# Performance work log

Measured on AMD Instinct MI355X. Metric: run time of the kernel, lower is better.

The kernel has to match this reference:

```python
"""Hybrid bidirectional encoder trunk: DEPTH post-norm (DeepNorm) layers, each with
a parallel-branch token mixer (short gated conv | GQA with qk-RMSNorm and 2-D axial
rotary | FNet-style grouped 2-D Fourier mixing) merged by per-channel sigmoid gates,
followed by a ConvGLU channel mixer. The same parameters serve two request groups.

Inputs:  x_prompt (BATCH, SEQ, D_MODEL), x_sample (DEC_BATCH, DEC_SEQ, D_MODEL),
         per-layer weights stacked on a leading DEPTH axis.
Outputs: (y_prompt (BATCH, SEQ, D_MODEL), y_sample (DEC_BATCH, DEC_SEQ, D_MODEL)).
"""
import jax, jax.numpy as jnp
from jax import lax

D_MODEL = 2048
BATCH = 1
SEQ = 8192
DEPTH = 4
DEC_BATCH = 1
DEC_SEQ = 16384

GRID_W = 64
D_CONV = 512
CONV_WIDTH = 3
N_HEADS = 8
N_KV_HEADS = 2
HEAD_DIM = 128
D_ATTN = N_HEADS * HEAD_DIM
D_KV = N_KV_HEADS * HEAD_DIM
Q_BLOCK = 128
ROPE_THETA = 10000.0
N_FOURIER_GROUPS = 4
FOURIER_GROUP = 128
D_FOURIER = N_FOURIER_GROUPS * FOURIER_GROUP
N_BRANCHES = 3
D_IN = 3 * D_CONV + D_ATTN + 2 * D_KV + D_FOURIER + N_BRANCHES * D_MODEL
D_FF = 5632
LN_EPS = 1e-5
QK_EPS = 1e-6
DEEPNORM_ALPHA = (2 * DEPTH) ** 0.25
DEEPNORM_BETA = (8 * DEPTH) ** -0.25


def _split_points():
    sizes = [D_CONV, D_CONV, D_CONV, D_ATTN, D_KV, D_KV, D_FOURIER]
    pts, acc = [], 0
    for s in sizes:
        acc += s
        pts.append(acc)
    return pts


def layer_norm(x, g, b):
    xf = x.astype(jnp.float32)
    mu = jnp.mean(xf, axis=-1, keepdims=True)
    xc = xf - mu
    var = jnp.mean(xc * xc, axis=-1, keepdims=True)
    y = xc * lax.rsqrt(var + LN_EPS) * g.astype(jnp.float32) + b.astype(jnp.float32)
    return y.astype(x.dtype)


def rms_norm(x, g):
    xf = x.astype(jnp.float32)
    y = xf * lax.rsqrt(jnp.mean(xf * xf, axis=-1, keepdims=True) + QK_EPS) * g.astype(jnp.float32)
    return y.astype(x.dtype)


def dwconv3(x, w):
    xp = jnp.pad(x, ((0, 0), (1, 1), (0, 0)))
    return xp[:, :-2] * w[0] + xp[:, 1:-1] * w[1] + xp[:, 2:] * w[2]


def axial_rope_tables(seq_len, dtype):
    rows = seq_len // GRID_W
    row = jnp.repeat(jnp.arange(rows, dtype=jnp.float32), GRID_W)
    col = jnp.tile(jnp.arange(GRID_W, dtype=jnp.float32), rows)
    half = HEAD_DIM // 2
    inv_freq = ROPE_THETA ** (-jnp.arange(0, half, 2, dtype=jnp.float32) / half)
    ang = jnp.stack([row[:, None] * inv_freq, col[:, None] * inv_freq], axis=1)
    ang = ang[:, None, :, None, :]
    return jnp.cos(ang).astype(dtype), jnp.sin(ang).astype(dtype)


def apply_axial_rope(x, cos, sin):
    shp = x.shape
    xr = x.reshape(shp[:-1] + (2, 2, HEAD_DIM // 4))
    rot = jnp.stack([-xr[..., 1, :], xr[..., 0, :]], axis=-2)
    return (xr * cos + rot * sin).reshape(shp)


def block_attention(q, k, v):
    b, s = q.shape[0], q.shape[1]
    n_blk = s // Q_BLOCK
    grp = N_HEADS // N_KV_HEADS
    qb = (q * (HEAD_DIM ** -0.5)).reshape(b, n_blk, Q_BLOCK, N_KV_HEADS, grp, HEAD_DIM)
    qb = qb.transpose(1, 0, 2, 3, 4, 5)

    def one_block(qblk):
        sc = jnp.einsum('bqkgd,bskd->bkgqs', qblk, k, preferred_element_type=jnp.float32)
        p = jax.nn.softmax(sc, axis=-1).astype(v.dtype)
        return jnp.einsum('bkgqs,bskd->bqkgd', p, v)

    ob = lax.map(one_block, qb)
    return ob.transpose(1, 0, 2, 3, 4, 5).reshape(b, s, D_ATTN)


def token_mixer(x, w_in, conv_w, q_gain, k_gain, w_conv_out, w_attn_out, w_fourier_out, w_o, cos, sin):
    b, s, _ = x.shape
    u = x @ w_in
    cb, cc, cx, q, k, v, f, g = jnp.split(u, _split_points(), axis=-1)
    y_a = (cb * dwconv3(cc * cx, conv_w)) @ w_conv_out
    q = apply_axial_rope(rms_norm(q.reshape(b, s, N_HEADS, HEAD_DIM), q_gain), cos, sin)
    k = apply_axial_rope(rms_norm(k.reshape(b, s, N_KV_HEADS, HEAD_DIM), k_gain), cos, sin)
    v = v.reshape(b, s, N_KV_HEADS, HEAD_DIM)
    y_b = block_attention(q, k, v) @ w_attn_out
    ff = f.reshape(b, s, N_FOURIER_GROUPS, FOURIER_GROUP).astype(jnp.float32)
    fr = jnp.fft.fft2(ff, axes=(1, 3), norm='ortho').real.astype(x.dtype).reshape(b, s, D_FOURIER)
    y_c = fr @ w_fourier_out
    gates = jax.nn.sigmoid(g.astype(jnp.float32)).astype(x.dtype).reshape(b, s, N_BRANCHES, D_MODEL)
    merged = gates[:, :, 0] * y_a + gates[:, :, 1] * y_b + gates[:, :, 2] * y_c
    return merged @ w_o


def channel_mixer(x, w_up, ffn_conv_w, w_down):
    hg, hv = jnp.split(x @ w_up, 2, axis=-1)
    h = jax.nn.silu(dwconv3(hg, ffn_conv_w)) * hv
    return h @ w_down


def trunk(x, w_in, conv_w, q_gain, k_gain, w_conv_out, w_attn_out, w_fourier_out, w_o,
          ln1_g, ln1_b, w_up, ffn_conv_w, w_down, ln2_g, ln2_b):
    cos, sin = axial_rope_tables(x.shape[1], x.dtype)
    for l in range(DEPTH):
        t = token_mixer(x, w_in[l], conv_w[l], q_gain[l], k_gain[l], w_conv_out[l],
                        w_attn_out[l], w_fourier_out[l], w_o[l], cos, sin)
        x = layer_norm(DEEPNORM_ALPHA * x + t, ln1_g[l], ln1_b[l])
        c = channel_mixer(x, w_up[l], ffn_conv_w[l], w_down[l])
        x = layer_norm(DEEPNORM_ALPHA * x + c, ln2_g[l], ln2_b[l])
    return x


def _normal(k, shape, scale):
    return jax.random.normal(k, shape, jnp.float32) * scale


def setup_inputs(seed: int = 0) -> dict:
    key = jax.random.key(seed)
    ks = jax.random.split(key, 20)
    L = DEPTH
    return {
        'x_prompt': _normal(ks[0], (BATCH, SEQ, D_MODEL), 1.0),
        'x_sample': _normal(ks[1], (DEC_BATCH, DEC_SEQ, D_MODEL), 1.0),
        'w_in': _normal(ks[2], (L, D_MODEL, D_IN), D_MODEL ** -0.5),
        'conv_w': _normal(ks[3], (L, CONV_WIDTH, D_CONV), CONV_WIDTH ** -0.5),
        'q_gain': 1.0 + _normal(ks[4], (L, HEAD_DIM), 0.02),
        'k_gain': 1.0 + _normal(ks[5], (L, HEAD_DIM), 0.02),
        'w_conv_out': _normal(ks[6], (L, D_CONV, D_MODEL), D_CONV ** -0.5),
        'w_attn_out': _normal(ks[7], (L, D_ATTN, D_MODEL), D_ATTN ** -0.5),
        'w_fourier_out': _normal(ks[8], (L, D_FOURIER, D_MODEL), D_FOURIER ** -0.5),
        'w_o': _normal(ks[9], (L, D_MODEL, D_MODEL), DEEPNORM_BETA * D_MODEL ** -0.5),
        'ln1_g': 1.0 + _normal(ks[10], (L, D_MODEL), 0.02),
        'ln1_b': _normal(ks[11], (L, D_MODEL), 0.02),
        'w_up': _normal(ks[12], (L, D_MODEL, 2 * D_FF), D_MODEL ** -0.5),
        'ffn_conv_w': _normal(ks[13], (L, CONV_WIDTH, D_FF), CONV_WIDTH ** -0.5),
        'w_down': _normal(ks[14], (L, D_FF, D_MODEL), DEEPNORM_BETA * D_FF ** -0.5),
        'ln2_g': 1.0 + _normal(ks[15], (L, D_MODEL), 0.02),
        'ln2_b': _normal(ks[16], (L, D_MODEL), 0.02),
    }


def reference(x_prompt, x_sample, w_in, conv_w, q_gain, k_gain, w_conv_out, w_attn_out,
              w_fourier_out, w_o, ln1_g, ln1_b, w_up, ffn_conv_w, w_down, ln2_g, ln2_b):
    y_prompt = trunk(x_prompt, w_in, conv_w, q_gain, k_gain, w_conv_out, w_attn_out,
                     w_fourier_out, w_o, ln1_g, ln1_b, w_up, ffn_conv_w, w_down, ln2_g, ln2_b)
    y_sample = trunk(x_sample, w_in, conv_w, q_gain, k_gain, w_conv_out, w_attn_out,
                     w_fourier_out, w_o, ln1_g, ln1_b, w_up, ffn_conv_w, w_down, ln2_g, ln2_b)
    return (y_prompt, y_sample)
```

## Files before the change

kernel.hip:

```cpp
#include <hip/hip_runtime.h>
#include <cstdio>
#include <cstdint>
#define MK_PER_PHASE_DEFAULT 0
#define DUP_MASK 0
namespace pg8 {
#define PG8_LAS __attribute__((address_space(3)))
typedef unsigned short bf16_t;
typedef short bf16x8 __attribute__((ext_vector_type(8)));
typedef float f32x4 __attribute__((ext_vector_type(4)));
typedef unsigned u32x4 __attribute__((ext_vector_type(4)));
constexpr int BM = 256, BK = 64, HALF = 128, HTB = HALF * BK * 2  , STAGE_BYTES = 8 * HTB, NXCD = 8, WGM = 8;

__host__ __device__ __forceinline__ int lds_byte(int r, int c) { const int st = (r >> 4) * 2 + (c >> 5), rr = r & 15, cc = c & 31, ob = rr * 64 + cc * 2; return st * 1024 + (ob ^ (((ob >> 9) & 1) << 5)); }
__host__ __device__ __forceinline__ void stage_rc(int b, int& R, int& C) { const int st = b / 1024, sb = b % 1024, swz = sb ^ (((sb >> 9) & 1) << 5); R = (st >> 1) * 16 + swz / 64; C = (st & 1) * 32 + (swz % 64) / 2; }
__host__ __device__ __forceinline__ int perm32(int rho) { const int n = rho >> 4, i = rho & 15; return 8 * (i >> 2) + 4 * n + (i & 3); }

struct Unit { int pm, pn; };
struct Gemm { const bf16_t* A; const bf16_t* Bt; int M, N, K; };

struct StaticOrder {
    int nM, nN, nwg, G, c;
    __host__ __device__ void init(int M, int N, int G_, int c_) { nM = M / BM; nN = N / BM; nwg = nM * nN; G = G_; c = c_; }
    __host__ __device__ bool next(int i, Unit& u) const {
        const long L = (long)i * G + c; if (L >= nwg) return false;
// ... 18 lines not shown
        const bool gate = u.pn >= gate_tile0;
#pragma unroll
        for (int ai = 0; ai < 2; ++ai)
#pragma unroll
            for (int m = 0; m < 4; ++m) { bf16_t* rowp = O + (size_t)(row0 + ai * HALF + m * 16) * ldc + col0;
#pragma unroll
                for (int bj = 0; bj < 2; ++bj) { f32x4 v0 = acc[ai][bj][m][0], v1 = acc[ai][bj][m][1];
                    if (gate) {
#pragma unroll
                        for (int j = 0; j < 4; ++j) { v0[j] = sigmoid_f(v0[j]); v1[j] = sigmoid_f(v1[j]); } }
                    u32x4 w; w.x = cvt_pk_bf16(v0[0], v0[1]); w.y = cvt_pk_bf16(v0[2], v0[3]); w.z = cvt_pk_bf16(v1[0], v1[1]); w.w = cvt_pk_bf16(v1[2], v1[3]);
                    *(u32x4*)(rowp + bj * HALF) = w;
#if defined(PROBE_DUP_STORE)
                    asm volatile("" : "+v"(w) :: "memory"); *(u32x4*)(rowp + bj * HALF) = w;
#endif
                    } }
    }
};
template <int MODE> struct EpiMerge {
    static constexpr bool PERM = true, AFTER_DRAIN = false;
    bf16_t* MG; int ldc; const bf16_t* G; int ldg;
    __device__ __forceinline__ void operator()(const f32x4 (&acc)[2][2][4][2], const Unit& u, int wr, int wc, int fr, int fq) const {
        const int row0 = u.pm * BM + wr * 64 + fr, col0 = u.pn * BM + wc * 32 + 8 * fq;
#pragma unroll
        for (int ai = 0; ai < 2; ++ai)
#pragma unroll
            for (int m = 0; m < 4; ++m) { const size_t row = (size_t)(row0 + ai * HALF + m * 16); bf16_t* rowp = MG + row * ldc + col0; const bf16_t* gp = G + row * ldg + col0;
#pragma unroll
                for (int bj = 0; bj < 2; ++bj) { const f32x4 a0 = acc[ai][bj][m][0], a1 = acc[ai][bj][m][1];
                    const u32x4 g = *(const u32x4*)(gp + bj * HALF);
                    float r[8] = {bf_lo(g.x) * a0[0], bf_hi(g.x) * a0[1], bf_lo(g.y) * a0[2], bf_hi(g.y) * a0[3], bf_lo(g.z) * a1[0], bf_hi(g.z) * a1[1], bf_lo(g.w) * a1[2], bf_hi(g.w) * a1[3]};
                    if (MODE) { const u32x4 p = *(const u32x4*)(rowp + bj * HALF);
                        r[0] += bf_lo(p.x); r[1] += bf_hi(p.x); r[2] += bf_lo(p.y); r[3] += bf_hi(p.y); r[4] += bf_lo(p.z); r[5] += bf_hi(p.z); r[6] += bf_lo(p.w); r[7] += bf_hi(p.w); }
                    u32x4 w; w.x = cvt_pk_bf16(r[0], r[1]); w.y = cvt_pk_bf16(r[2], r[3]); w.z = cvt_pk_bf16(r[4], r[5]); w.w = cvt_pk_bf16(r[6], r[7]);
                    *(u32x4*)(rowp + bj * HALF) = w; }
                asm volatile("" ::: "memory"); }
    }
};
struct EpiResid {
    static constexpr bool PERM = false, AFTER_DRAIN = false;
    const float* baseP; const float* baseS; int split_pm; float* out; int ldc; float alpha;
    __device__ __forceinline__ void operator()(const f32x4 (&acc)[2][2][4][2], const Unit& u, int wr, int wc, int fr, int fq) const {
        const int row0 = u.pm * BM + wr * 64 + fr, col0 = u.pn * BM + wc * 32 + 4 * fq;
        const float* base = (u.pm < split_pm) ? baseP : baseS;
#pragma unroll
        for (int ai = 0; ai < 2; ++ai)
#pragma unroll
            for (int m = 0; m < 4; ++m) { const size_t off = (size_t)(row0 + ai * HALF + m * 16) * ldc + col0;
#pragma unroll
                for (int bj = 0; bj < 2; ++bj)
#pragma unroll
                    for (int n = 0; n < 2; ++n) { const f32x4 b = *(const f32x4*)(base + off + bj * HALF + n * 16); *(f32x4*)(out + off + bj * HALF + n * 16) = b * alpha + acc[ai][bj][m][n]; }
                asm volatile("" ::: "memory"); }
    }
};

template <class Epi, class Sched, bool ALIGN_EPI = false, bool SP2 = false>
__device__ __forceinline__ void gemm_phase(PG8_LAS unsigned char* lds, const Gemm g, const Sched& S, const Epi& E) {
    int tid_l = threadIdx.x; asm volatile("" : "+v"(tid_l));
    const int tid = tid_l, wid = __builtin_amdgcn_readfirstlane(tid >> 6), lane = tid & 63, wr = wid >> 2, wc = wid & 3, fr = lane & 15, fq = lane >> 4;
    const int K = g.K, nt = K / BK;
    unsigned voffA[2], voffB[2];
#pragma unroll
    for (int i = 0; i < 2; ++i) { int R, C; stage_rc(tid * 16 + i * 8192, R, C); const int Rb = Epi::PERM ? ((R & ~31) + perm32(R & 31)) : R;
        voffA[i] = (unsigned)(R * K + C) * 2u; voffB[i] = (unsigned)(Rb * K + C) * 2u; }
    const size_t kstep = (size_t)(BK * 2);
    const size_t hstep = (size_t)HALF * K * 2;
    const size_t tstep = 2 * hstep;
    const unsigned ldsw = (unsigned)wid * 1024u;
    const int aoff = lds_byte(wr * 64 + fr, fq * 8), boff = lds_byte(wc * 32 + fr, fq * 8);
#define PG8_SA(b, h) (((b) * 2 + (h)) * HTB)
#define PG8_SB(b, h) ((4 + (b) * 2 + (h)) * HTB)
#define PG8_STAGE(bufoff, gbase, voff) do { _Pragma("unroll") for (int _i = 0; _i < 2; ++_i) \
        __builtin_amdgcn_global_load_lds((const unsigned*)((const char*)(gbase) + (voff)[_i]), (PG8_LAS unsigned*)(lds + (bufoff) + ldsw + _i * 8192), 16, 0, 0); } while (0)
#define PG8_LDA(dst, b, h) do { _Pragma("unroll") for (int m = 0; m < 4; ++m) _Pragma("unroll") for (int k = 0; k < 2; ++k) dst[m][k] = *(const PG8_LAS bf16x8*)(lds + PG8_SA(b, h) + aoff + m * 2048 + k * 1024); } while (0)
#define PG8_LDB(dst, b, h) do { _Pragma("unroll") for (int n = 0; n < 2; ++n) _Pragma("unroll") for (int k = 0; k < 2; ++k) dst[n][k] = *(const PG8_LAS bf16x8*)(lds + PG8_SB(b, h) + boff + n * 2048 + k * 1024); } while (0)
#define PG8_MMA(ai, bj, At, Bt) do { __builtin_amdgcn_s_setprio(1); _Pragma("unroll") for (int m = 0; m < 4; ++m) _Pragma("unroll") for (int n = 0; n < 2; ++n) _Pragma("unroll") for (int k = 0; k < 2; ++k) \
        acc[ai][bj][m][n] = __builtin_amdgcn_mfma_f32_16x16x32_bf16(Bt[n][k], At[m][k], acc[ai][bj][m][n], 0, 0, 0); __builtin_amdgcn_s_setprio(0); } while (0)
#define PG8_WAIT_V(n) asm volatile("s_waitcnt vmcnt(" #n ")" ::: "memory")
#define PG8_WAIT_L(n) asm volatile("s_waitcnt lgkmcnt(" #n ")" ::: "memory")
#define PG8_BAR __builtin_amdgcn_s_barrier()
#define PG8_SCHED __builtin_amdgcn_sched_barrier(0)
    Unit cur, nxt; int ui = 0;
    if (!S.next(0, cur)) return;
    f32x4 acc[2][2][4][2];
#pragma unroll
    for (int a = 0; a < 2; ++a)
#pragma unroll
        for (int b = 0; b < 2; ++b)
#pragma unroll
            for (int m = 0; m < 4; ++m)
#pragma unroll
                for (int n = 0; n < 2; ++n) acc[a][b][m][n] = (f32x4){0.f, 0.f, 0.f, 0.f};
    bf16x8 At[4][2], B0[2][2], B1[2][2];
    const char* cA = (const char*)g.A + (size_t)cur.pm * tstep; const char* cB = (const char*)g.Bt + (size_t)cur.pn * tstep;
    S.a_ready(cur);
    if constexpr (SP2) {
        PG8_STAGE(PG8_SB(0, 0), cB, voffB); PG8_STAGE(PG8_SB(0, 1), cB + hstep, voffB); PG8_STAGE(PG8_SA(0, 0), cA, voffA); PG8_STAGE(PG8_SA(0, 1), cA + hstep, voffA);
        if (wr == 1) PG8_BAR;
        PG8_WAIT_V(2); PG8_BAR;
        PG8_STAGE(PG8_SB(1, 0), cB + kstep, voffB); PG8_STAGE(PG8_SA(1, 0), cA + kstep, voffA); PG8_STAGE(PG8_SB(1, 1), cB + hstep + kstep, voffB);
        PG8_WAIT_V(6); PG8_BAR;
    } else {
        PG8_STAGE(PG8_SB(0, 0), cB, voffB); PG8_STAGE(PG8_SA(0, 0), cA, voffA); PG8_STAGE(PG8_SB(0, 1), cB + hstep, voffB); PG8_STAGE(PG8_SA(0, 1), cA + hstep, voffA);
        if (wr == 1) PG8_BAR;
        PG8_WAIT_V(4); PG8_BAR;
// ... 327 lines not shown
  __syncthreads(); RESC(alB);
  finishSM(pB0, pB1, alB, l_reg, pa0, pa1, pa2, pa3); SBAR();
  pv_d0(o, vb0 + (int)SHM_V, pa0, pa1, pa2, pa3);
  if (hi == 0) li_l[r32] = l_reg; asm volatile("s_waitcnt lgkmcnt(0)" ::: "memory");
  float rli[16];
#pragma unroll
  for (int r = 0; r < 16; ++r) rli[r] = __builtin_amdgcn_rcpf(li_l[crow(r, hi)]);
  bf16* Ow = Ob + (long)(wid * QBLK) * LDO;
#pragma unroll
  for (int r = 0; r < 16; ++r) { int orow = crow(r, hi);
#pragma unroll
    for (int d0 = 0; d0 < 4; ++d0) { const unsigned w = cvtpk(o[d0][r] * rli[r], 0.f); Ow[(long)orow * LDO + d0 * 32 + r32] = (bf16)(w & 0xffffu); } }
#undef SLOAD
#undef SWRITE
#undef SWAIT
#undef RESC
}
#undef KSWZ
#undef SBAR
}

constexpr int NWAVES = 8;
#ifndef MK_PER_PHASE
#define MK_PER_PHASE MK_PER_PHASE_DEFAULT
#endif
constexpr int DM = 2048, SP = 8192, SS = 16384, M = SP + SS, DEPTH = 4;
constexpr int D_CONV = 512, D_ATTN = 1024, D_KV = 256, D_FOUR = 512, D_IN = 9728, D_FF = 5632;
constexpr int C_CB = 0, C_CC = 512, C_CX = 1024, C_Q = 1536, C_K = 2560, C_V = 2816, C_F = 3072, C_G = 3584;
constexpr float LN_EPS = 1e-5f, QK_EPS = 1e-6f;
constexpr float DN_ALPHA = 1.6817928305074290f;

constexpr size_t MiB = 1u << 20;
constexpr size_t WS_CTL = 0, CTL_ZERO_BYTES = 1 * MiB;
constexpr size_t WS_TAB = 1 * MiB;
constexpr size_t TAB_MA64 = 0, TAB_MA128 = 16384, TAB_MB = 16384 + 65536, TAB_ROPE = 16384 + 65536 + 131072;
constexpr size_t WS_WIN = 2 * MiB;
constexpr size_t WS_WCO = WS_WIN + 38 * MiB;
constexpr size_t WS_WAO = WS_WCO + 2 * MiB;
constexpr size_t WS_WFO = WS_WAO + 4 * MiB;
constexpr size_t WS_WO  = WS_WFO + 4 * MiB;
constexpr size_t WS_WUP = WS_WO + 8 * MiB;
constexpr size_t WS_WDN = WS_WUP + 44 * MiB;
constexpr size_t WS_XB  = WS_WDN + 22 * MiB;
constexpr size_t WS_T   = WS_XB + 96 * MiB;
constexpr size_t WS_U   = WS_T;
constexpr size_t WS_AIN = WS_U + 456 * MiB;
constexpr size_t WS_QR  = WS_AIN + 24 * MiB;
constexpr size_t WS_KR  = WS_QR + 48 * MiB;
constexpr size_t WS_VR  = WS_KR + 12 * MiB;
constexpr size_t WS_ATT = WS_VR + 12 * MiB;
constexpr size_t WS_F1  = WS_ATT + 48 * MiB;
constexpr size_t WS_ZC  = WS_F1 + 48 * MiB;
constexpr size_t WS_MG  = WS_ZC + 48 * MiB;
constexpr size_t WS_H   = WS_T;
constexpr size_t WS_HH  = WS_H + 528 * MiB;
constexpr size_t WS_END = WS_T + 792 * MiB;
static_assert(WS_MG + 96 * MiB == WS_END && WS_HH + 264 * MiB == WS_END, "d_ws map");
constexpr int CW_BAR = 4096;

constexpr int RING_OFF = 0, RING_BYTES = 131072;
constexpr int LDSCTL_OFF = RING_BYTES, MISC_OFF = LDSCTL_OFF + 320;
constexpr int LDS_BYTES = 147456;
static_assert(MISC_OFF + 128 <= LDS_BYTES, "LDS map");
static_assert(att::SHM_ATTN <= RING_BYTES, "attention scratch fits the ring region");

#define GAS __attribute__((address_space(1)))
#define LAS __attribute__((address_space(3)))
typedef unsigned short bf16;
typedef unsigned v4u __attribute__((ext_vector_type(4)));
typedef unsigned v2u __attribute__((ext_vector_type(2)));
typedef float f32x4 __attribute__((ext_vector_type(4)));
typedef float f32x2 __attribute__((ext_vector_type(2)));
typedef float f32x16 __attribute__((ext_vector_type(16)));
typedef short bf16x8 __attribute__((ext_vector_type(8)));
typedef GAS unsigned gu32;
#define RLX_AGENT __ATOMIC_RELAXED, __HIP_MEMORY_SCOPE_AGENT
#define LDS_WAIT() asm volatile("s_waitcnt lgkmcnt(0)" ::: "memory")
#define VM_WAIT() asm volatile("s_waitcnt vmcnt(0)" ::: "memory")
__device__ __forceinline__ unsigned f2bf(float f) { unsigned u = __builtin_bit_cast(unsigned, f); return (u + 0x7fffu + ((u >> 16) & 1u)) >> 16; }
__device__ __forceinline__ unsigned pk2(float lo, float hi) { return f2bf(lo) | (f2bf(hi) << 16); }
__device__ __forceinline__ float bfl(unsigned w) { return __builtin_bit_cast(float, w << 16); }
__device__ __forceinline__ float bfh(unsigned w) { return __builtin_bit_cast(float, w & 0xffff0000u); }
__device__ __forceinline__ void unpack8(const v4u w, float (&f)[8]) { f[0] = bfl(w.x); f[1] = bfh(w.x); f[2] = bfl(w.y); f[3] = bfh(w.y); f[4] = bfl(w.z); f[5] = bfh(w.z); f[6] = bfl(w.w); f[7] = bfh(w.w); }
__device__ __forceinline__ v4u pack8(const float (&f)[8]) { v4u w; w.x = pk2(f[0], f[1]); w.y = pk2(f[2], f[3]); w.z = pk2(f[4], f[5]); w.w = pk2(f[6], f[7]); return w; }

#define XB_TMO      128
#define XB_XCNT(j)  (256  + 64 * (j))
#define XB_XSUB(j)  (1280 + 64 * (j))
#define XB_XGEN(j)  (2304 + 64 * (j))
#define XB_TOP      3328
#define XB_TOPGEN   3392
#define XCD_BAR_WORDS 3456
#define XB_SPIN_CAP (1u << 18)

__device__ __forceinline__ unsigned xb_ld(unsigned* p)              { return __hip_atomic_load(p, __ATOMIC_RELAXED, __HIP_MEMORY_SCOPE_AGENT); }
__device__ __forceinline__ unsigned xb_add(unsigned* p, unsigned v) { return __hip_atomic_fetch_add(p, v, __ATOMIC_RELAXED, __HIP_MEMORY_SCOPE_AGENT); }
__device__ __forceinline__ unsigned xb_xcc_id() { return (unsigned)__builtin_amdgcn_s_getreg((3 << 11) | 20) & 0xFu; }
#define XB_SPIN(cond, bar) do { unsigned _sp = 0; while (cond) { __builtin_amdgcn_s_sleep(1); \
    if ((++_sp & 255u) == 0u) { if (xb_ld(&(bar)[XB_TMO])) break; if (_sp > XB_SPIN_CAP) { atomicAdd(&(bar)[XB_TMO], 1u); break; } } } } while (0)

struct XcdBarrier {
    unsigned* bar; unsigned x;
    volatile LAS unsigned* st;
};

__device__ __forceinline__ XcdBarrier xcd_barrier_post(unsigned* bar, volatile LAS unsigned* st) {
    XcdBarrier b; b.bar = bar; b.x = xb_xcc_id(); b.st = st;
    if (threadIdx.x == 0) (void)xb_add(&bar[XB_XCNT(b.x)], 1u);
    return b;
}
__device__ __forceinline__ void xcd_barrier_complete(unsigned* bar, unsigned x, unsigned& nloc, unsigned& nx) {
    const unsigned G = gridDim.x * gridDim.y * gridDim.z;
    unsigned sum, cnt, mine, sp = 0u;
    for (;;) {
        sum = 0u; cnt = 0u; mine = 0u;
#pragma unroll
// ... 6 lines not shown
}

__device__ __forceinline__ void xcd_barrier(const XcdBarrier& b) {
    asm volatile("s_waitcnt vmcnt(0)" ::: "memory");
    __syncthreads();
    if (threadIdx.x == 0) {
        unsigned* bar = b.bar;
        __builtin_amdgcn_s_waitcnt(0);
        unsigned nloc = b.st[0], nx = b.st[1];
        if (nloc == 0u) { xcd_barrier_complete(bar, b.x, nloc, nx); b.st[0] = nloc; b.st[1] = nx; }
        const unsigned old = xb_add(&bar[XB_XSUB(b.x)], 1u);
        const unsigned gen = old / nloc;
        if (old + 1u == (gen + 1u) * nloc) {
            __builtin_amdgcn_fence(__ATOMIC_RELEASE, "agent");
            asm volatile("s_waitcnt vmcnt(0)" ::: "memory");
            const unsigned og = xb_add(&bar[XB_TOP], 1u);
            const unsigned tg = og / nx;
            if (og + 1u == (tg + 1u) * nx) xb_add(&bar[XB_TOPGEN], 1u);
            else XB_SPIN(xb_ld(&bar[XB_TOPGEN]) == tg, bar);
            __builtin_amdgcn_fence(__ATOMIC_ACQUIRE, "agent");
            xb_add(&bar[XB_XGEN(b.x)], 1u);
            asm volatile("s_waitcnt vmcnt(0)" ::: "memory");
        } else {
            XB_SPIN(xb_ld(&bar[XB_XGEN(b.x)]) == gen, bar);
            __builtin_amdgcn_fence(__ATOMIC_ACQUIRE, "agent");
            asm volatile("s_waitcnt vmcnt(0)" ::: "memory");
        }
    }
    __syncthreads();
}

struct Args { const float* in[17]; float* out; unsigned char* ws; int ph_lo, ph_hi; };
struct Frame {
    LAS unsigned char* lds;
    volatile LAS unsigned* MISC;
    gu32* ctl;
    int vcu, G, NGW;
    const __attribute__((address_space(4))) unsigned long long* kp;
    float* X;
    unsigned char* ws;
};
#define PHASE_BASES(F) unsigned long long ws_o = (unsigned long long)(F).ws; asm volatile("" : "+s"(ws_o)); unsigned char* const ws = (unsigned char*)(GAS unsigned char*)ws_o; \
    const __attribute__((address_space(4))) unsigned long long* kp_l = (F).kp; asm volatile("" : "+s"(kp_l)); (void)ws; (void)kp_l
#define KIN(i) ((const float*)(const GAS float*)kp_l[i])
#define LANEIDS(F) int tid_l = threadIdx.x; asm volatile("" : "+v"(tid_l)); const int tid = tid_l, lane = tid & 63, wave = __builtin_amdgcn_readfirstlane(tid >> 6), gw = (F).vcu * NWAVES + wave; (void)tid; (void)lane; (void)wave; (void)gw
__device__ __forceinline__ float wave_sum(float v) {
#pragma unroll
    for (int o = 1; o < 64; o <<= 1) v += __shfl_xor(v, o);
    return v;
}
__device__ __forceinline__ float hw_cos_rev(float rev) { return __builtin_amdgcn_cosf(rev); }
__device__ __forceinline__ float hw_sin_rev(float rev) { return __builtin_amdgcn_sinf(rev); }

__device__ __forceinline__ void transpose_item(const float* W, int K, int N, bf16* WT, LAS float* scr, int item, int lane) {
    const int nblk = N / 32, kb = item / nblk, nb = item % nblk, k0 = 64 * kb, n0 = 32 * nb;
    const int c4 = (lane & 7) * 4;
#pragma unroll
    for (int i = 0; i < 8; ++i) { const int kk = 8 * i + (lane >> 3); const f32x4 v = *(const GAS f32x4*)(W + (size_t)(k0 + kk) * N + n0 + c4);
        LAS float* s = scr + kk * 33 + c4; s[0] = v.x; s[1] = v.y; s[2] = v.z; s[3] = v.w; }
    LDS_WAIT(); asm volatile("" ::: "memory");
    const int c = lane & 7;
#pragma unroll
    for (int j = 0; j < 4; ++j) { const int n = (lane >> 3) + 8 * j; const LAS float* s = scr + (8 * c) * 33 + n;
        v4u o; o.x = pk2(s[0 * 33], s[1 * 33]); o.y = pk2(s[2 * 33], s[3 * 33]); o.z = pk2(s[4 * 33], s[5 * 33]); o.w = pk2(s[6 * 33], s[7 * 33]);
        *(GAS v4u*)(WT + (size_t)(n0 + n) * K + k0 + 8 * c) = o; }
    LDS_WAIT(); asm volatile("" ::: "memory");
}
__device__ __forceinline__ void convert_weights(Frame& F, int l) {
    LANEIDS(F); PHASE_BASES(F);
    LAS float* scr = (LAS float*)(F.lds + RING_OFF + wave * 16384);
    LAS float* tab = (LAS float*)(F.lds + RING_OFF + 7 * 16384 + 12288);
    if (tid < 128) tab[tid] = hw_cos_rev((float)tid * (1.0f / 128.0f)) * 0.08838834764831845f;
    __syncthreads();
    const float* w_in = KIN(2) + (size_t)l * DM * D_IN;      const float* w_co = KIN(6) + (size_t)l * D_CONV * DM;
    const float* w_ao = KIN(7) + (size_t)l * D_ATTN * DM;    const float* w_fo = KIN(8) + (size_t)l * D_FOUR * DM;
    const float* w_o  = KIN(9) + (size_t)l * DM * DM;        const float* w_up = KIN(12) + (size_t)l * DM * 2 * D_FF;
    const float* w_dn = KIN(14) + (size_t)l * D_FF * DM;
    constexpr int I_IN = (DM / 64) * (D_IN / 32), I_CO = (D_CONV / 64) * (DM / 32), I_AO = (D_ATTN / 64) * (DM / 32), I_O = (DM / 64) * (DM / 32),
                  I_UP = (DM / 64) * (2 * D_FF / 32), I_DN = (D_FF / 64) * (DM / 32);
    constexpr int NITEMS = I_IN + I_CO + I_AO + I_O + I_UP + I_DN;
    for (int it = gw; it < NITEMS; it += F.NGW) {
        int r = it;
        if (r < I_IN) { transpose_item(w_in, DM, D_IN, (bf16*)(ws + WS_WIN), scr, r, lane); continue; } r -= I_IN;
        if (r < I_CO) { transpose_item(w_co, D_CONV, DM, (bf16*)(ws + WS_WCO), scr, r, lane); continue; } r -= I_CO;
        if (r < I_AO) { transpose_item(w_ao, D_ATTN, DM, (bf16*)(ws + WS_WAO), scr, r, lane); continue; } r -= I_AO;
        if (r < I_O)  { transpose_item(w_o, DM, DM, (bf16*)(ws + WS_WO), scr, r, lane); continue; } r -= I_O;
        if (r < I_UP) { transpose_item(w_up, DM, 2 * D_FF, (bf16*)(ws + WS_WUP), scr, r, lane); continue; } r -= I_UP;
        transpose_item(w_dn, D_FF, DM, (bf16*)(ws + WS_WDN), scr, r, lane);
    }
    bf16* WFO = (bf16*)(ws + WS_WFO);
    for (int task = gw; task < 32 * 4 * 16; task += F.NGW) {
        const int nb = task & 31, g = (task >> 5) & 3, cblk = task >> 7, n = nb * 64 + lane, c0 = cblk * 8;
        float ac[8], as[8];
#pragma unroll
        for (int e = 0; e < 8; ++e) { ac[e] = 0.f; as[e] = 0.f; }
        const float* wp = w_fo + (size_t)(g * 128) * DM + n;
#pragma unroll 16
        for (int kc = 0; kc < 128; ++kc) { const float w = wp[(size_t)kc * DM];
#pragma unroll
            for (int e = 0; e < 8; ++e) { const int idx = ((c0 + e) * kc) & 127; ac[e] += tab[idx] * w; as[e] += tab[(idx + 96) & 127] * w; } }
        *(GAS v4u*)(WFO + (size_t)n * 1024 + g * 128 + c0) = pack8(ac);
        *(GAS v4u*)(WFO + (size_t)n * 1024 + 512 + g * 128 + c0) = pack8(as);
    }
    __syncthreads();
}
__device__ __forceinline__ void prologue_tables(Frame& F) {
    LANEIDS(F); PHASE_BASES(F);
    unsigned char* tabp = ws + WS_TAB;
    const int gt = (gw * 64 + lane), NGT = F.NGW * 64;
    bf16* MA64 = (bf16*)(tabp + TAB_MA64); bf16* MA128 = (bf16*)(tabp + TAB_MA128); bf16* MB = (bf16*)(tabp + TAB_MB); f32x2* ROPE = (f32x2*)(tabp + TAB_ROPE);
    for (int i = gt; i < 128 * 64; i += NGT) { const int j = i >> 6, t = i & 63, k = j & 63; const float rev = (float)((k * t) & 63) * (1.0f / 64.0f);
        const float v = (j < 64 ? hw_cos_rev(rev) : -hw_sin_rev(rev)) * 0.125f; MA64[i] = (bf16)f2bf(v); }
    for (int i = gt; i < 256 * 128; i += NGT) { const int j = i >> 7, t = i & 127, k = j & 127; const float rev = (float)((k * t) & 127) * (1.0f / 128.0f);
        const float v = (j < 128 ? hw_cos_rev(rev) : -hw_sin_rev(rev)) * 0.08838834764831845f; MA128[i] = (bf16)f2bf(v); }
    for (int i = gt; i < 256 * 256; i += NGT) { const int j = i >> 8, c = i & 255, po = j >> 7, k2 = j & 127, pi = c >> 7, t2 = c & 127; const float rev = (float)((k2 * t2) & 127) * (1.0f / 128.0f);
        const float cs = hw_cos_rev(rev), sn = hw_sin_rev(rev); const float v = (po == pi ? cs : (po == 0 ? sn : -sn)) * 0.08838834764831845f; MB[i] = (bf16)f2bf(v); }
    for (int i = gt; i < 256 * 32; i += NGT) { const int pos = i >> 5, j = i & 31;
        const double inv_freq = (double)__builtin_amdgcn_exp2f((float)j * (-13.287712379549449f / 32.0f));
        double rev = (double)pos * inv_freq * 0.15915494309189535; rev -= __builtin_rint(rev);
        ROPE[i] = (f32x2){hw_cos_rev((float)rev), hw_sin_rev((float)rev)}; }
    bf16* XB = (bf16*)(ws + WS_XB);
    for (size_t i = (size_t)gt; i < (size_t)M * DM / 8; i += (size_t)NGT) { const size_t e = i * 8; const float* src = e < (size_t)SP * DM ? KIN(0) + e : KIN(1) + (e - (size_t)SP * DM);
        const f32x4 a = *(const GAS f32x4*)src, b = *(const GAS f32x4*)(src + 4);
        v4u o; o.x = pk2(a.x, a.y); o.y = pk2(a.z, a.w); o.z = pk2(b.x, b.y); o.w = pk2(b.z, b.w); *(GAS v4u*)(XB + e) = o; }
}

__device__ __forceinline__ int seq_pos(int row) { return row < SP ? row : row - SP; }
__device__ __forceinline__ int seq_len(int row) { return row < SP ? SP : SS; }
__device__ __forceinline__ void e1_rows(Frame& F, int l) {
    LANEIDS(F); PHASE_BASES(F);
    const bf16* U = (const bf16*)(ws + WS_U);
    bf16* AIN = (bf16*)(ws + WS_AIN); bf16* QR = (bf16*)(ws + WS_QR); bf16* KR = (bf16*)(ws + WS_KR); bf16* VR = (bf16*)(ws + WS_VR);
    const f32x2* ROPE = (const f32x2*)(ws + WS_TAB + TAB_ROPE);
    const int c8 = lane * 8;
    const float* cw = KIN(3) + (size_t)l * 3 * D_CONV;
    float w0[8], w1[8], w2[8];
#pragma unroll
    for (int e = 0; e < 8; ++e) { w0[e] = cw[c8 + e]; w1[e] = cw[D_CONV + c8 + e]; w2[e] = cw[2 * D_CONV + c8 + e]; }
    const int i16 = lane & 15, d8 = i16 * 8;
    float qg[8], kg[8];
// ... 101 lines not shown
            acc[jt] = __builtin_amdgcn_mfma_f32_32x32x16_bf16(a, b, acc[jt], 0, 0, 0); }
    }
#pragma unroll
    for (int jt = 0; jt < 4; ++jt)
#pragma unroll
        for (int r = 0; r < 16; ++r) { const int k2 = 32 * jt + crow16(r, hi);
            ZC[(size_t)(base + k1 + N1 * k2) * 1024 + jh * 512 + col0 + r32] = (bf16)f2bf(acc[jt][r]); }
}
__device__ __forceinline__ void fourier_b(Frame& F) {
    LANEIDS(F); PHASE_BASES(F);
    for (int task = gw; task < 6144; task += F.NGW) {
        const int jh = task & 1, tk = task >> 1;
        if (tk < 2048) fourier_b_task(F, lane, SP, 128, tk >> 4, (tk & 15) * 32, jh);
        else { const int tt = tk - 2048; fourier_b_task(F, lane, 0, 64, tt >> 4, (tt & 15) * 32, jh); }
    }
}

__device__ __forceinline__ void attention_phase(Frame& F, unsigned char* lds_generic) {
    PHASE_BASES(F);
    const bf16* QR = (const bf16*)(ws + WS_QR); const bf16* KR = (const bf16*)(ws + WS_KR); const bf16* VR = (const bf16*)(ws + WS_VR); bf16* ATT = (bf16*)(ws + WS_ATT);
    for (int ui = (int)blockIdx.x; ui < 768; ui += F.G) {
        int base, S, head, qb;
        if (ui < 512) { const int cc = ui & 255, rnd = ui >> 8; head = cc & 7; qb = 2 * (cc >> 3) + rnd; base = SP; S = SS; }
        else { const int cc = ui - 512; head = cc & 7; qb = cc >> 3; base = 0; S = SP; }
        const size_t qoff = (size_t)(base + qb * 256) * D_ATTN + head * 128, koff = (size_t)base * D_KV + (head >> 2) * 128;
        att::attn_dense_body(QR + qoff, KR + koff, VR + koff, ATT + qoff, S, (char*)lds_generic + RING_OFF);
        __syncthreads();
    }
}

__device__ __forceinline__ void ln_rows(Frame& F, int gi, int bi, int l, bool wb) {
    LANEIDS(F); PHASE_BASES(F);
    bf16* XB = (bf16*)(ws + WS_XB);
    const float* g = KIN(gi) + l * DM; const float* b = KIN(bi) + l * DM;
    f32x4 gv[8], bv[8];
#pragma unroll
    for (int j = 0; j < 8; ++j) { gv[j] = *((const GAS f32x4*)g + lane + 64 * j); bv[j] = *((const GAS f32x4*)b + lane + 64 * j); }
    for (int row = gw; row < M; row += F.NGW) {
        GAS f32x4* xr = (GAS f32x4*)(F.X + (size_t)row * DM) + lane;
        f32x4 v[8]; float s = 0.f;
#pragma unroll
        for (int j = 0; j < 8; ++j) { v[j] = xr[64 * j]; s += (v[j].x + v[j].y) + (v[j].z + v[j].w); }
        const float mean = wave_sum(s) * (1.f / DM); float s2 = 0.f;
#pragma unroll
        for (int j = 0; j < 8; ++j) { v[j] = v[j] - mean; s2 += (v[j].x * v[j].x + v[j].y * v[j].y) + (v[j].z * v[j].z + v[j].w * v[j].w); }
        const float rstd = 1.f / sqrtf(wave_sum(s2) * (1.f / DM) + LN_EPS);
        GAS v2u* o8 = (GAS v2u*)(XB + (size_t)row * DM) + lane;
#pragma unroll
        for (int j = 0; j < 8; ++j) { const f32x4 y = v[j] * rstd * gv[j] + bv[j]; xr[64 * j] = y;
            if (wb) { v2u w; w.x = pk2(y.x, y.y); w.y = pk2(y.z, y.w); o8[64 * j] = w; } }
    }
}

__device__ __forceinline__ void e2_rows(Frame& F, int l) {
    LANEIDS(F); PHASE_BASES(F);
    const bf16* H = (const bf16*)(ws + WS_H); bf16* HH = (bf16*)(ws + WS_HH);
    const float* cw = KIN(13) + (size_t)l * 3 * D_FF;
    for (int task = gw; task < 11 * (M / 16); task += F.NGW) {
        const int cb = task % 11, chunk = task / 11, c8 = cb * 512 + lane * 8;
        float w0[8], w1[8], w2[8];
#pragma unroll
        for (int e = 0; e < 8; ++e) { w0[e] = cw[c8 + e]; w1[e] = cw[D_FF + c8 + e]; w2[e] = cw[2 * D_FF + c8 + e]; }
#pragma unroll 4
        for (int i = 0; i < 16; ++i) {
            const int row = chunk * 16 + i, t = seq_pos(row), sl = seq_len(row);
            const bf16* hr = H + (size_t)row * (2 * D_FF) + c8;
            const v4u g1 = *(const GAS v4u*)hr, hv = *(const GAS v4u*)(hr + D_FF);
            v4u g0 = {0u, 0u, 0u, 0u}, g2 = g0;
            if (t > 0) g0 = *(const GAS v4u*)(hr - 2 * D_FF);
            if (t + 1 < sl) g2 = *(const GAS v4u*)(hr + 2 * D_FF);
            float a0[8], a1[8], a2[8], v[8], o[8];
            unpack8(g0, a0); unpack8(g1, a1); unpack8(g2, a2); unpack8(hv, v);
#pragma unroll
            for (int e = 0; e < 8; ++e) { const float c = w0[e] * a0[e] + w1[e] * a1[e] + w2[e] * a2[e];
                o[e] = c * __builtin_amdgcn_rcpf(1.0f + __builtin_amdgcn_exp2f(c * -1.4426950408889634f)) * v[e]; }
            *(GAS v4u*)(HH + (size_t)row * D_FF + c8) = pack8(o);
        }
    }
}

#ifndef EN_MASK
#define EN_MASK 0xFFFF
#endif
#define EN(b) ((EN_MASK >> (b)) & 1)
#ifndef DUP_MASK
#define DUP_MASK 0
#endif
#define DUP(b) ((DUP_MASK >> (b)) & 1)
constexpr int PH_PER_LAYER = 10, N_PHASES = 1 + DEPTH * PH_PER_LAYER;
__global__ void __launch_bounds__(NWAVES * 64, 2) mk_fwd(Args args) {
    extern __shared__ __attribute__((aligned(16))) unsigned char lds[];
    Frame F;
    F.lds = (LAS unsigned char*)lds;
    F.MISC = (volatile LAS unsigned*)(F.lds + MISC_OFF);
    F.G = gridDim.x; { const int bx = blockIdx.x; F.vcu = (F.G % 8 == 0) ? (bx % 8) * (F.G / 8) + bx / 8 : bx; }
    F.NGW = F.G * NWAVES;
    F.kp = (const __attribute__((address_space(4))) unsigned long long*)__builtin_amdgcn_kernarg_segment_ptr();
    F.X = args.out; F.ws = args.ws;
    F.ctl = (gu32*)(args.ws + WS_CTL);
    for (int u = threadIdx.x; u < (LDS_BYTES - LDSCTL_OFF) / 4; u += NWAVES * 64) ((LAS unsigned*)(F.lds + LDSCTL_OFF))[u] = 0u;
    __syncthreads();
    XcdBarrier bar; bar.bar = (unsigned*)(F.ctl + CW_BAR); bar.x = 0; bar.st = nullptr;
    const int lo = args.ph_lo, hi = args.ph_hi;
    if (hi - lo > 1) bar = xcd_barrier_post((unsigned*)(F.ctl + CW_BAR), F.MISC + 8);
#define IN(k) (lo <= (k) && (k) < hi)
#define SEAM(k) do { if (IN(k) && IN((k) + 1)) xcd_barrier(bar); } while (0)

    if (EN(10) && IN(0)) { prologue_tables(F); convert_weights(F, 0); if (DUP(9)) convert_weights(F, 0); }
    SEAM(0);

    for (int l = 0; l < DEPTH; ++l) {
        const int pb = 1 + l * PH_PER_LAYER;
        if (EN(0) && IN(pb + 0)) { PHASE_BASES(F); bf16* const XB = (bf16*)(ws + WS_XB); bf16* const U = (bf16*)(ws + WS_U);
            pg8::Gemm g{XB, (const bf16*)(ws + WS_WIN), M, D_IN, DM}; pg8::StaticOrder S; S.init(M, D_IN, F.G, (int)blockIdx.x);
            pg8::EpiU E{U, D_IN, C_G / 256};
            pg8::gemm_phase<pg8::EpiU, pg8::StaticOrder, true, true>(F.lds + RING_OFF, g, S, E);
        }
        SEAM(pb + 0);
        if (EN(1) && IN(pb + 1)) { e1_rows(F, l); fourier_a(F); if (DUP(1)) { e1_rows(F, l); fourier_a(F); } }
        SEAM(pb + 1);
        if (EN(2) && IN(pb + 2)) { if (EN(14)) fourier_b(F); if (DUP(14)) fourier_b(F); if (EN(15)) attention_phase(F, lds); if (DUP(15)) attention_phase(F, lds); }
        SEAM(pb + 2);
        if (EN(3) && IN(pb + 3)) { PHASE_BASES(F); bf16* const U = (bf16*)(ws + WS_U);
            bf16* MG = (bf16*)(ws + WS_MG);
            pg8::StaticOrder S; S.init(M, DM, F.G, (int)blockIdx.x);
            pg8::GemmSeg g{{(const bf16*)(ws + WS_AIN), (const bf16*)(ws + WS_ATT), (const bf16*)(ws + WS_ZC)}, {(const bf16*)(ws + WS_WCO), (const bf16*)(ws + WS_WAO), (const bf16*)(ws + WS_WFO)}, {D_CONV, D_ATTN, 1024}, M, DM};
            pg8::EpiMergeSeg E{MG, DM, U + C_G, D_IN, DM};
            pg8::gemm_phase_seg<pg8::EpiMergeSeg, pg8::StaticOrder, 3>(F.lds + RING_OFF, g, S, E);
        }
        SEAM(pb + 3);
        if (EN(4) && IN(pb + 4)) { PHASE_BASES(F);
            pg8::Gemm g{(const bf16*)(ws + WS_MG), (const bf16*)(ws + WS_WO), M, DM, DM}; pg8::StaticOrder S; S.init(M, DM, F.G, (int)blockIdx.x);
            const float* bP = l == 0 ? KIN(0) : F.X; const float* bS = l == 0 ? KIN(1) - (size_t)SP * DM : F.X;
            pg8::EpiResid E{bP, bS, SP / 256, F.X, DM, DN_ALPHA};
            pg8::gemm_phase<pg8::EpiResid, pg8::StaticOrder, true, true>(F.lds + RING_OFF, g, S, E);
        }
        SEAM(pb + 4);
        if (EN(5) && IN(pb + 5)) ln_rows(F, 10, 11, l, true);
        SEAM(pb + 5);
        if (EN(6) && IN(pb + 6)) { PHASE_BASES(F); bf16* const XB = (bf16*)(ws + WS_XB);
            pg8::Gemm g{XB, (const bf16*)(ws + WS_WUP), M, 2 * D_FF, DM}; pg8::StaticOrder S; S.init(M, 2 * D_FF, F.G, (int)blockIdx.x);
            pg8::EpiU E{(bf16*)(ws + WS_H), 2 * D_FF, 1 << 30};
            pg8::gemm_phase<pg8::EpiU, pg8::StaticOrder, true, true>(F.lds + RING_OFF, g, S, E);
        }
        SEAM(pb + 6);
        if (EN(7) && IN(pb + 7)) { e2_rows(F, l); if (DUP(7)) e2_rows(F, l); }
        SEAM(pb + 7);
        if (EN(8) && IN(pb + 8)) { PHASE_BASES(F);
            pg8::Gemm g{(const bf16*)(ws + WS_HH), (const bf16*)(ws + WS_WDN), M, DM, D_FF}; pg8::StaticOrder S; S.init(M, DM, F.G, (int)blockIdx.x);
            pg8::EpiResid E{F.X, F.X, SP / 256, F.X, DM, DN_ALPHA};
            pg8::gemm_phase<pg8::EpiResid, pg8::StaticOrder, true, true>(F.lds + RING_OFF, g, S, E);
        }
        SEAM(pb + 8);
        if (EN(9) && IN(pb + 9)) { ln_rows(F, 15, 16, l, l + 1 < DEPTH); if (l + 1 < DEPTH) { convert_weights(F, l + 1); if (DUP(9)) convert_weights(F, l + 1); } }
        SEAM(pb + 9);
    }
#undef IN
#undef SEAM
}

extern "C" void kernel_launch(void* const* d_in, const int* in_sizes, int n_in, void* d_out, int out_size, void* d_ws, size_t ws_size, hipStream_t stream) {
    static int grid = 0;
    if (grid == 0) {
        if (n_in != 17 || in_sizes[0] != SP * DM || in_sizes[1] != SS * DM || out_size != M * DM || ws_size < WS_END) {
            fprintf(stderr, "kernel_launch: shape mismatch (n_in %d, in0 %d, in1 %d, out %d, ws %zu; need ws >= %zu); nothing launched\n", n_in, n_in > 0 ? in_sizes[0] : -1, n_in > 1 ? in_sizes[1] : -1, out_size, ws_size, (size_t)WS_END); grid = -1; return; }
        int dev = 0, cus = 0, per_cu = 0;
        if (hipGetDevice(&dev) != hipSuccess || hipDeviceGetAttribute(&cus, hipDeviceAttributeMultiprocessorCount, dev) != hipSuccess) { fprintf(stderr, "kernel_launch: device query failed\n"); grid = -1; return; }
        if (hipFuncSetAttribute((const void*)mk_fwd, hipFuncAttributeMaxDynamicSharedMemorySize, LDS_BYTES) != hipSuccess) { fprintf(stderr, "kernel_launch: hipFuncSetAttribute failed\n"); grid = -1; return; }
        if (hipOccupancyMaxActiveBlocksPerMultiprocessor(&per_cu, (const void*)mk_fwd, NWAVES * 64, LDS_BYTES) != hipSuccess || per_cu < 1)
            fprintf(stderr, "kernel_launch: note: occupancy query reports %d workgroups per CU\n", per_cu);
        (void)hipGetLastError();
        grid = cus;
    }
    if (grid < 0) return;
    if (hipMemsetAsync((char*)d_ws + WS_CTL, 0, CTL_ZERO_BYTES, stream) != hipSuccess) { fprintf(stderr, "kernel_launch: memset failed\n"); return; }
    Args a{};
    for (int i = 0; i < 17; ++i) a.in[i] = (const float*)d_in[i];
    a.out = (float*)d_out; a.ws = (unsigned char*)d_ws;
#if MK_PER_PHASE
    for (int p = 0; p < N_PHASES; ++p) { a.ph_lo = p; a.ph_hi = p + 1; hipLaunchKernelGGL(mk_fwd, dim3(grid), dim3(NWAVES * 64), LDS_BYTES, stream, a); }
#else
    a.ph_lo = 0; a.ph_hi = N_PHASES; hipLaunchKernelGGL(mk_fwd, dim3(grid), dim3(NWAVES * 64), LDS_BYTES, stream, a);
#endif
    const hipError_t le = hipPeekAtLastError();
    if (le != hipSuccess) fprintf(stderr, "kernel_launch: launch failed: %s\n", hipGetErrorName(le));
}
```

Measured before the change: 19.12 ms.

## Fuse ConvGLU depthwise conv and SiLU gating into the up-projection GEMM epilogue

Rows of the up-projection weight are permuted so each 256-wide output tile holds matching gate and value columns. The GEMM epilogue can then apply the width-3 depthwise conv across rows, using lane shuffles and an LDS exchange for neighbours, plus SiLU gating, and write the gated half-width activations directly. This removes the write and re-read of the full 2*D_FF intermediate. Tile-boundary rows cannot see neighbours in other tiles, so their partial results go to a side buffer and a small fixup phase patches them. The cost is a more complex epilogue with an extra barrier and higher register pressure.

```diff
diff --git a/kernel.hip b/kernel.hip
--- a/kernel.hip
+++ b/kernel.hip
@@ -94,6 +94,59 @@
 #pragma unroll
                     for (int n = 0; n < 2; ++n) { const f32x4 b = *(const f32x4*)(base + off + bj * HALF + n * 16); *(f32x4*)(out + off + bj * HALF + n * 16) = b * alpha + acc[ai][bj][m][n]; }
                 asm volatile("" ::: "memory"); }
+    }
+};
+
+struct EpiGLU {
+    static constexpr bool PERM = true, AFTER_DRAIN = false;
+    bf16_t* HH; const float* cw; float* side; PG8_LAS float* ex;
+    static constexpr int DFF = 5632, SIDE_N = 96 * 2 * 5632;
+    __device__ __forceinline__ void operator()(const f32x4 (&acc)[2][2][4][2], const Unit& u, int wr, int wc, int fr, int fq) const {
+        const int lane = fq * 16 + fr, c0 = u.pn * 128 + wc * 32 + 8 * fq, cl = wc * 32 + 8 * fq;
+        float w0[8], w1[8], w2[8];
+        { const f32x4 a = *(const f32x4*)(cw + c0), b = *(const f32x4*)(cw + c0 + 4), c = *(const f32x4*)(cw + DFF + c0), d = *(const f32x4*)(cw + DFF + c0 + 4), e = *(const f32x4*)(cw + 2 * DFF + c0), f = *(const f32x4*)(cw + 2 * DFF + c0 + 4);
+#pragma unroll
+          for (int j = 0; j < 4; ++j) { w0[j] = a[j]; w0[4 + j] = b[j]; w1[j] = c[j]; w1[4 + j] = d[j]; w2[j] = e[j]; w2[4 + j] = f[j]; } }
+#pragma unroll
+        for (int ai = 0; ai < 2; ++ai) { const int rb = 2 * ai + wr;
+            if (fr == 0)  { *(PG8_LAS f32x4*)(ex + (rb * 2 + 0) * 128 + cl) = acc[ai][0][0][0]; *(PG8_LAS f32x4*)(ex + (rb * 2 + 0) * 128 + cl + 4) = acc[ai][0][0][1]; }
+            if (fr == 15) { *(PG8_LAS f32x4*)(ex + (rb * 2 + 1) * 128 + cl) = acc[ai][0][3][0]; *(PG8_LAS f32x4*)(ex + (rb * 2 + 1) * 128 + cl + 4) = acc[ai][0][3][1]; } }
+        asm volatile("s_waitcnt lgkmcnt(0)" ::: "memory"); __builtin_amdgcn_s_barrier(); asm volatile("" ::: "memory");
+        const int srcU = (fr < 15) ? lane + 1 : lane - 15, srcD = (fr > 0) ? lane - 1 : lane + 15;
+#pragma unroll
+        for (int ai = 0; ai < 2; ++ai) { const int rb = 2 * ai + wr;
+            float exu[8], exd[8];
+            { f32x4 a = {0.f, 0.f, 0.f, 0.f}, b = a, c = a, d = a;
+              if (rb < 3) { a = *(const PG8_LAS f32x4*)(ex + ((rb + 1) * 2 + 0) * 128 + cl); b = *(const PG8_LAS f32x4*)(ex + ((rb + 1) * 2 + 0) * 128 + cl + 4); }
+              if (rb > 0) { c = *(const PG8_LAS f32x4*)(ex + ((rb - 1) * 2 + 1) * 128 + cl); d = *(const PG8_LAS f32x4*)(ex + ((rb - 1) * 2 + 1) * 128 + cl + 4); }
+#pragma unroll
+              for (int j = 0; j < 4; ++j) { exu[j] = a[j]; exu[4 + j] = b[j]; exd[j] = c[j]; exd[4 + j] = d[j]; } }
+#pragma unroll
+            for (int m = 0; m < 4; ++m) {
+                float x[8], v[8], up[8], dn[8], o[8], cv[8];
+#pragma unroll
+                for (int j = 0; j < 4; ++j) { x[j] = acc[ai][0][m][0][j]; x[4 + j] = acc[ai][0][m][1][j]; v[j] = acc[ai][1][m][0][j]; v[4 + j] = acc[ai][1][m][1][j]; }
+#pragma unroll
+                for (int e = 0; e < 8; ++e) {
+                    float y = x[e], z = x[e];
+                    if (m < 3) { const float nx = acc[ai][0][m < 3 ? m + 1 : m][e >> 2][e & 3]; y = (fr == 0) ? nx : x[e]; }
+                    if (m > 0) { const float pv = acc[ai][0][m > 0 ? m - 1 : m][e >> 2][e & 3]; z = (fr == 15) ? pv : x[e]; }
+                    up[e] = __shfl(y, srcU, 64); dn[e] = __shfl(z, srcD, 64);
+                    if (m == 3) up[e] = (fr == 15) ? exu[e] : up[e];
+                    if (m == 0) dn[e] = (fr == 0) ? exd[e] : dn[e];
+                    cv[e] = w0[e] * dn[e] + w1[e] * x[e] + w2[e] * up[e];
+                    o[e] = cv[e] * __builtin_amdgcn_rcpf(1.0f + __builtin_amdgcn_exp2f(cv[e] * -1.4426950408889634f)) * v[e];
+                }
+                const size_t row = (size_t)(u.pm * BM + ai * HALF + wr * 64 + m * 16 + fr);
+                u32x4 w; w.x = cvt_pk_bf16(o[0], o[1]); w.y = cvt_pk_bf16(o[2], o[3]); w.z = cvt_pk_bf16(o[4], o[5]); w.w = cvt_pk_bf16(o[6], o[7]);
+                *(u32x4*)(HH + row * DFF + c0) = w;
+                const bool e0 = (rb == 0 && m == 0 && fr == 0), e1 = (rb == 3 && m == 3 && fr == 15);
+                if (e0 || e1) { float* sp = side + (size_t)((u.pm * 2 + (e1 ? 1 : 0)) * DFF + c0);
+                    *(f32x4*)(sp) = (f32x4){x[0], x[1], x[2], x[3]}; *(f32x4*)(sp + 4) = (f32x4){x[4], x[5], x[6], x[7]};
+                    *(f32x4*)(sp + SIDE_N) = (f32x4){cv[0], cv[1], cv[2], cv[3]}; *(f32x4*)(sp + SIDE_N + 4) = (f32x4){cv[4], cv[5], cv[6], cv[7]};
+                    *(f32x4*)(sp + 2 * SIDE_N) = (f32x4){v[0], v[1], v[2], v[3]}; *(f32x4*)(sp + 2 * SIDE_N + 4) = (f32x4){v[4], v[5], v[6], v[7]}; }
+            }
+        }
     }
 };
 
@@ -527,16 +580,16 @@
 constexpr size_t WS_F1  = WS_ATT + 48 * MiB;
 constexpr size_t WS_ZC  = WS_F1 + 48 * MiB;
 constexpr size_t WS_MG  = WS_ZC + 48 * MiB;
-constexpr size_t WS_H   = WS_T;
-constexpr size_t WS_HH  = WS_H + 528 * MiB;
+constexpr size_t WS_HH  = WS_T;
+constexpr size_t WS_SIDE = WS_HH + 264 * MiB;
 constexpr size_t WS_END = WS_T + 792 * MiB;
-static_assert(WS_MG + 96 * MiB == WS_END && WS_HH + 264 * MiB == WS_END, "d_ws map");
+static_assert(WS_MG + 96 * MiB == WS_END && WS_SIDE + 13 * MiB <= WS_MG, "d_ws map");
 constexpr int CW_BAR = 4096;
 
 constexpr int RING_OFF = 0, RING_BYTES = 131072;
-constexpr int LDSCTL_OFF = RING_BYTES, MISC_OFF = LDSCTL_OFF + 320;
+constexpr int LDSCTL_OFF = RING_BYTES, MISC_OFF = LDSCTL_OFF + 320, EXCH_OFF = LDSCTL_OFF + 1024;
 constexpr int LDS_BYTES = 147456;
-static_assert(MISC_OFF + 128 <= LDS_BYTES, "LDS map");
+static_assert(MISC_OFF + 128 <= EXCH_OFF && EXCH_OFF + 4096 <= LDS_BYTES, "LDS map");
 static_assert(att::SHM_ATTN <= RING_BYTES, "attention scratch fits the ring region");
 
 #define GAS __attribute__((address_space(1)))
@@ -649,7 +702,8 @@
 __device__ __forceinline__ float hw_cos_rev(float rev) { return __builtin_amdgcn_cosf(rev); }
 __device__ __forceinline__ float hw_sin_rev(float rev) { return __builtin_amdgcn_sinf(rev); }
 
-__device__ __forceinline__ void transpose_item(const float* W, int K, int N, bf16* WT, LAS float* scr, int item, int lane) {
+__device__ __forceinline__ int glu_row(int n) { return n < D_FF ? (n >> 7) * 256 + (n & 127) : ((n - D_FF) >> 7) * 256 + 128 + ((n - D_FF) & 127); }
+template <bool GLU = false> __device__ __forceinline__ void transpose_item(const float* W, int K, int N, bf16* WT, LAS float* scr, int item, int lane) {
     const int nblk = N / 32, kb = item / nblk, nb = item % nblk, k0 = 64 * kb, n0 = 32 * nb;
     const int c4 = (lane & 7) * 4;
 #pragma unroll
@@ -660,7 +714,7 @@
 #pragma unroll
     for (int j = 0; j < 4; ++j) { const int n = (lane >> 3) + 8 * j; const LAS float* s = scr + (8 * c) * 33 + n;
         v4u o; o.x = pk2(s[0 * 33], s[1 * 33]); o.y = pk2(s[2 * 33], s[3 * 33]); o.z = pk2(s[4 * 33], s[5 * 33]); o.w = pk2(s[6 * 33], s[7 * 33]);
-        *(GAS v4u*)(WT + (size_t)(n0 + n) * K + k0 + 8 * c) = o; }
+        *(GAS v4u*)(WT + (size_t)(GLU ? glu_row(n0 + n) : n0 + n) * K + k0 + 8 * c) = o; }
     LDS_WAIT(); asm volatile("" ::: "memory");
 }
 __device__ __forceinline__ void convert_weights(Frame& F, int l) {
@@ -682,7 +736,7 @@
         if (r < I_CO) { transpose_item(w_co, D_CONV, DM, (bf16*)(ws + WS_WCO), scr, r, lane); continue; } r -= I_CO;
         if (r < I_AO) { transpose_item(w_ao, D_ATTN, DM, (bf16*)(ws + WS_WAO), scr, r, lane); continue; } r -= I_AO;
         if (r < I_O)  { transpose_item(w_o, DM, DM, (bf16*)(ws + WS_WO), scr, r, lane); continue; } r -= I_O;
-        if (r < I_UP) { transpose_item(w_up, DM, 2 * D_FF, (bf16*)(ws + WS_WUP), scr, r, lane); continue; } r -= I_UP;
+        if (r < I_UP) { transpose_item<true>(w_up, DM, 2 * D_FF, (bf16*)(ws + WS_WUP), scr, r, lane); continue; } r -= I_UP;
         transpose_item(w_dn, D_FF, DM, (bf16*)(ws + WS_WDN), scr, r, lane);
     }
     bf16* WFO = (bf16*)(ws + WS_WFO);
@@ -890,30 +944,25 @@
     }
 }
 
-__device__ __forceinline__ void e2_rows(Frame& F, int l) {
+__device__ __forceinline__ void fixup_rows(Frame& F, int l) {
     LANEIDS(F); PHASE_BASES(F);
-    const bf16* H = (const bf16*)(ws + WS_H); bf16* HH = (bf16*)(ws + WS_HH);
+    bf16* HH = (bf16*)(ws + WS_HH); const float* side = (const float*)(ws + WS_SIDE);
     const float* cw = KIN(13) + (size_t)l * 3 * D_FF;
-    for (int task = gw; task < 11 * (M / 16); task += F.NGW) {
-        const int cb = task % 11, chunk = task / 11, c8 = cb * 512 + lane * 8;
-        float w0[8], w1[8], w2[8];
-#pragma unroll
-        for (int e = 0; e < 8; ++e) { w0[e] = cw[c8 + e]; w1[e] = cw[D_FF + c8 + e]; w2[e] = cw[2 * D_FF + c8 + e]; }
-#pragma unroll 4
-        for (int i = 0; i < 16; ++i) {
-            const int row = chunk * 16 + i, t = seq_pos(row), sl = seq_len(row);
-            const bf16* hr = H + (size_t)row * (2 * D_FF) + c8;
-            const v4u g1 = *(const GAS v4u*)hr, hv = *(const GAS v4u*)(hr + D_FF);
-            v4u g0 = {0u, 0u, 0u, 0u}, g2 = g0;
-            if (t > 0) g0 = *(const GAS v4u*)(hr - 2 * D_FF);
-            if (t + 1 < sl) g2 = *(const GAS v4u*)(hr + 2 * D_FF);
-            float a0[8], a1[8], a2[8], v[8], o[8];
-            unpack8(g0, a0); unpack8(g1, a1); unpack8(g2, a2); unpack8(hv, v);
-#pragma unroll
-            for (int e = 0; e < 8; ++e) { const float c = w0[e] * a0[e] + w1[e] * a1[e] + w2[e] * a2[e];
-                o[e] = c * __builtin_amdgcn_rcpf(1.0f + __builtin_amdgcn_exp2f(c * -1.4426950408889634f)) * v[e]; }
-            *(GAS v4u*)(HH + (size_t)row * D_FF + c8) = pack8(o);
-        }
+    constexpr int SIDE_N = 96 * 2 * D_FF;
+    const int gt = gw * 64 + lane, NGT = F.NGW * 64;
+    for (int idx = gt; idx < 96 * 2 * (D_FF / 8); idx += NGT) {
+        const int pe = idx / (D_FF / 8), c0 = (idx % (D_FF / 8)) * 8, pm = pe >> 1, edge = pe & 1;
+        const float* sp = side + (size_t)pe * D_FF + c0;
+        const bool has = edge ? (pm != SP / 256 - 1 && pm != M / 256 - 1) : (pm != 0 && pm != SP / 256);
+        const float* np = side + (size_t)(edge ? (pm + 1) * 2 : (pm - 1) * 2 + 1) * D_FF + c0;
+        const float* wp = cw + (edge ? 2 * D_FF : 0) + c0;
+        float o[8];
+#pragma unroll
+        for (int h = 0; h < 2; ++h) { const f32x4 cp = *(const GAS f32x4*)(sp + SIDE_N + 4 * h), hv = *(const GAS f32x4*)(sp + 2 * SIDE_N + 4 * h), w = *(const GAS f32x4*)(wp + 4 * h);
+            f32x4 nb = {0.f, 0.f, 0.f, 0.f}; if (has) nb = *(const GAS f32x4*)(np + 4 * h);
+#pragma unroll
+            for (int j = 0; j < 4; ++j) { const float c = cp[j] + w[j] * nb[j]; o[4 * h + j] = c * __builtin_amdgcn_rcpf(1.0f + __builtin_amdgcn_exp2f(c * -1.4426950408889634f)) * hv[j]; } }
+        *(GAS v4u*)(HH + (size_t)(pm * 256 + (edge ? 255 : 0)) * D_FF + c0) = pack8(o);
     }
 }
 
@@ -978,11 +1027,11 @@
         SEAM(pb + 5);
         if (EN(6) && IN(pb + 6)) { PHASE_BASES(F); bf16* const XB = (bf16*)(ws + WS_XB);
             pg8::Gemm g{XB, (const bf16*)(ws + WS_WUP), M, 2 * D_FF, DM}; pg8::StaticOrder S; S.init(M, 2 * D_FF, F.G, (int)blockIdx.x);
-            pg8::EpiU E{(bf16*)(ws + WS_H), 2 * D_FF, 1 << 30};
-            pg8::gemm_phase<pg8::EpiU, pg8::StaticOrder, true, true>(F.lds + RING_OFF, g, S, E);
+            pg8::EpiGLU E{(bf16*)(ws + WS_HH), KIN(13) + (size_t)l * 3 * D_FF, (float*)(ws + WS_SIDE), (PG8_LAS float*)(F.lds + EXCH_OFF)};
+            pg8::gemm_phase<pg8::EpiGLU, pg8::StaticOrder, true, true>(F.lds + RING_OFF, g, S, E);
         }
         SEAM(pb + 6);
-        if (EN(7) && IN(pb + 7)) { e2_rows(F, l); if (DUP(7)) e2_rows(F, l); }
+        if (EN(7) && IN(pb + 7)) { fixup_rows(F, l); if (DUP(7)) fixup_rows(F, l); }
         SEAM(pb + 7);
         if (EN(8) && IN(pb + 8)) { PHASE_BASES(F);
             pg8::Gemm g{(const bf16*)(ws + WS_HH), (const bf16*)(ws + WS_WDN), M, DM, D_FF}; pg8::StaticOrder S; S.init(M, DM, F.G, (int)blockIdx.x);
```

Measured after the change: 18.45 ms. 3.5% less time.
